# Optimization experiments

Measured on AMD Instinct MI355X. Metric: run time of the kernel, lower is better.

## Reference

```python
import jax, jax.numpy as jnp
from jax import lax
import numpy as np

D_MODEL = 1024
BATCH = 32
SEQ = 2048
DEPTH = 1
DEC_BATCH = 16
DEC_SEQ = 16
PAST_LEN = 4096

CHUNK = 64
HEAD_DIM = 64
H_A = 8
H_B = 8
W_A = H_A * HEAD_DIM
W_B = H_B * HEAD_DIM
BAND_CHUNKS = 8
BAND_PAST = BAND_CHUNKS * CHUNK
BAND_LEN = BAND_PAST + CHUNK
MAX_REL = 128
Q_BLOCK = 128
PLE_DIM = 256
PEER_HEADS = 8
PEER_DK = 128
N_KEYS = 128
N_EXPERTS = N_KEYS * N_KEYS
PEER_TOPK = 16
PEER_TOKEN_BLOCK = 256
RMS_EPS = 1e-6
FORGET_BIAS_INIT = 3.0
IN_W = 3 * W_A + H_A + 3 * W_B + 2 * D_MODEL
IN_SPLITS = [int(s) for s in np.cumsum([W_A, W_A, W_A, H_A, W_B, W_B, W_B, D_MODEL])]


def rms_norm(x, g):
    xf = x.astype(jnp.float32)
    y = xf * lax.rsqrt(jnp.mean(xf * xf, axis=-1, keepdims=True) + RMS_EPS)
    return (y * g.astype(jnp.float32)).astype(x.dtype)


def mixer_projections(h, g_mix, w_in, b_f, qn_a, kn_a, qn_b, kn_b):
    B, T, _ = h.shape
    n1 = rms_norm(h, g_mix)
    z = n1 @ w_in
    qa, ka, va, fl, qb, kb, vb, ga, gb = jnp.split(z, IN_SPLITS, axis=-1)
    qa = rms_norm(qa.reshape(B, T, H_A, HEAD_DIM), qn_a)
    ka = rms_norm(ka.reshape(B, T, H_A, HEAD_DIM), kn_a)
    va = va.reshape(B, T, H_A, HEAD_DIM)
    qb = rms_norm(qb.reshape(B, T, H_B, HEAD_DIM), qn_b)
    kb = rms_norm(kb.reshape(B, T, H_B, HEAD_DIM), kn_b)
    vb = vb.reshape(B, T, H_B, HEAD_DIM)
    log_f = jax.nn.log_sigmoid(fl.astype(jnp.float32) + b_f.astype(jnp.float32))
    return qa, ka, va, log_f, qb, kb, vb, jax.nn.sigmoid(ga), jax.nn.sigmoid(gb)


def forgetting_attention_prompt(q, k, v, log_f):
    B, T, H, Dh = q.shape
    c = jnp.cumsum(log_f, axis=1)
    cT = c.transpose(0, 2, 1)
    nb = T // Q_BLOCK
    qb = q.reshape(B, nb, Q_BLOCK, H, Dh).transpose(1, 0, 2, 3, 4)
    cb = cT.reshape(B, H, nb, Q_BLOCK).transpose(2, 0, 1, 3)
    kpos = jnp.arange(T)
    scale = HEAD_DIM ** -0.5

    def block(args):
        i, qi, ci = args
        s = jnp.einsum('bqhd,bkhd->bhqk', qi, k).astype(jnp.float32) * scale
        s = s + ci[..., None] - cT[:, :, None, :]
        qpos = i * Q_BLOCK + jnp.arange(Q_BLOCK)
        s = jnp.where(kpos[None, :] <= qpos[:, None], s, -jnp.inf)
        p = jax.nn.softmax(s, axis=-1).astype(v.dtype)
        return jnp.einsum('bhqk,bkhd->bqhd', p, v)

    out = lax.map(block, (jnp.arange(nb), qb, cb))
    return out.transpose(1, 0, 2, 3, 4).reshape(B, T, H * Dh)


def forgetting_attention_sample(q, k_new, v_new, logf_new, k_cache, v_cache, logf_cache):
    B, n, H, Dh = q.shape
    P = k_cache.shape[1]
    k = jnp.concatenate([k_cache.astype(k_new.dtype), k_new], axis=1)
    v = jnp.concatenate([v_cache.astype(v_new.dtype), v_new], axis=1)
    c = jnp.cumsum(jnp.concatenate([logf_cache.astype(jnp.float32), logf_new], axis=1), axis=1)
    cT = c.transpose(0, 2, 1)
    s = jnp.einsum('bqhd,bkhd->bhqk', q, k).astype(jnp.float32) * (HEAD_DIM ** -0.5)
    s = s + cT[:, :, P:, None] - cT[:, :, None, :]
    mask = jnp.arange(P + n)[None, :] <= (P + jnp.arange(n))[:, None]
    s = jnp.where(mask, s, -jnp.inf)
    p = jax.nn.softmax(s, axis=-1).astype(v.dtype)
    return jnp.einsum('bhqk,bkhd->bqhd', p, v).reshape(B, n, H * Dh)


def rel_bias_lookup(rel_bias, rel):
    idx = jnp.clip(rel, -MAX_REL, MAX_REL) + MAX_REL
    return rel_bias[:, idx].astype(jnp.float32)


def chunk_band_prompt(q, k, v, rel_bias):
    B, T, H, Dh = q.shape
    nc = T // CHUNK
    kp = jnp.pad(k, ((0, 0), (BAND_PAST, 0), (0, 0), (0, 0)))
    vp = jnp.pad(v, ((0, 0), (BAND_PAST, 0), (0, 0), (0, 0)))
    qc = q.reshape(B, nc, CHUNK, H, Dh).transpose(1, 0, 2, 3, 4)
    i = jnp.arange(CHUNK)
    j = jnp.arange(BAND_LEN)
    bias = rel_bias_lookup(rel_bias, (j[None, :] - BAND_PAST) - i[:, None])
    scale = HEAD_DIM ** -0.5

    def chunk(args):
        c, qi = args
        kb = lax.dynamic_slice_in_dim(kp, c * CHUNK, BAND_LEN, axis=1)
        vb = lax.dynamic_slice_in_dim(vp, c * CHUNK, BAND_LEN, axis=1)
        s = jnp.einsum('bqhd,bkhd->bhqk', qi, kb).astype(jnp.float32) * scale + bias
        s = jnp.where(j >= BAND_PAST - c * CHUNK, s, -jnp.inf)
        p = jax.nn.softmax(s, axis=-1).astype(vb.dtype)
        return jnp.einsum('bhqk,bkhd->bqhd', p, vb)

    out = lax.map(chunk, (jnp.arange(nc), qc))
    return out.transpose(1, 0, 2, 3, 4).reshape(B, T, H * Dh)


def chunk_band_sample(q, k_new, v_new, k_cache, v_cache, rel_bias):
    B, n, H, Dh = q.shape
    L = k_cache.shape[1]
    k = jnp.concatenate([k_cache.astype(k_new.dtype), k_new], axis=1)
    v = jnp.concatenate([v_cache.astype(v_new.dtype), v_new], axis=1)
    i = jnp.arange(n)
    j = jnp.arange(L + n)
    bias = rel_bias_lookup(rel_bias, (j[None, :] - L) - i[:, None])
    s = jnp.einsum('bqhd,bkhd->bhqk', q, k).astype(jnp.float32) * (HEAD_DIM ** -0.5) + bias
    p = jax.nn.softmax(s, axis=-1).astype(v.dtype)
    return jnp.einsum('bhqk,bkhd->bqhd', p, v).reshape(B, n, H * Dh)


def peer_ffn(x, w_q, sub_keys, u, v):
    T, D = x.shape
    pad = (-T) % PEER_TOKEN_BLOCK
    xb = jnp.pad(x, ((0, pad), (0, 0))).reshape(-1, PEER_TOKEN_BLOCK, D)

    def block(xi):
        t = xi.shape[0]
        q = (xi @ w_q).reshape(t, PEER_HEADS, 2, PEER_DK // 2)
        s = jnp.einsum('thpc,hpnc->thpn', q, sub_keys).astype(jnp.float32)
        top_s, top_i = lax.top_k(s, PEER_TOPK)
        cand_s = (top_s[:, :, 0, :, None] + top_s[:, :, 1, None, :]).reshape(t, PEER_HEADS, PEER_TOPK * PEER_TOPK)
        cand_i = (top_i[:, :, 0, :, None] * N_KEYS + top_i[:, :, 1, None, :]).reshape(t, PEER_HEADS, PEER_TOPK * PEER_TOPK)
        best_s, pos = lax.top_k(cand_s, PEER_TOPK)
        idx = jnp.take_along_axis(cand_i, pos, axis=-1)
        g = jax.nn.softmax(best_s, axis=-1)
        hid = jax.nn.gelu(jnp.einsum('thkd,td->thk', u[idx], xi).astype(jnp.float32))
        wgt = (g * hid).astype(xi.dtype)
        return jnp.einsum('thk,thkd->td', wgt, v[idx])

    return lax.map(block, xb).reshape(-1, D)[:T]


def merge_and_channel(h, ya, yb, ga, gb, p_l, w_up_a, w_up_b, w_out, g_ffn, peer_wq, peer_subkeys,
                      peer_u, peer_v, g_ple, w_ple_gate, w_ple_proj):
    merged = ga * (ya @ w_up_a) + gb * (yb @ w_up_b)
    h = h + merged @ w_out
    B, T, D = h.shape
    n2 = rms_norm(h, g_ffn)
    h = h + peer_ffn(n2.reshape(B * T, D), peer_wq, peer_subkeys, peer_u, peer_v).reshape(B, T, D)
    gate = jax.nn.sigmoid(rms_norm(h, g_ple) @ w_ple_gate)
    return h + gate * (p_l @ w_ple_proj)


def setup_inputs(seed: int = 0) -> dict:
    key = jax.random.key(seed)
    ks = jax.random.split(key, 28)
    nrm = lambda k, shape, s=1.0: jax.random.normal(k, shape, jnp.float32) * s
    lb = min(BAND_PAST, PAST_LEN)
    return {
        "x_prompt": nrm(ks[0], (BATCH, SEQ, D_MODEL)),
        "x_sample": nrm(ks[1], (DEC_BATCH, DEC_SEQ, D_MODEL)),
        "cache_a_k": nrm(ks[2], (DEPTH, DEC_BATCH, PAST_LEN, H_A, HEAD_DIM)),
        "cache_a_v": nrm(ks[3], (DEPTH, DEC_BATCH, PAST_LEN, H_A, HEAD_DIM)),
        "cache_a_logf": jax.nn.log_sigmoid(nrm(ks[4], (DEPTH, DEC_BATCH, PAST_LEN, H_A)) + FORGET_BIAS_INIT),
        "cache_b_k": nrm(ks[5], (DEPTH, DEC_BATCH, lb, H_B, HEAD_DIM)),
        "cache_b_v": nrm(ks[6], (DEPTH, DEC_BATCH, lb, H_B, HEAD_DIM)),
        "p_prompt": nrm(ks[7], (DEPTH, BATCH, SEQ, PLE_DIM)),
        "p_sample": nrm(ks[8], (DEPTH, DEC_BATCH, DEC_SEQ, PLE_DIM)),
        "g_mix": 1.0 + nrm(ks[9], (DEPTH, D_MODEL), 0.02),
        "w_in": nrm(ks[10], (DEPTH, D_MODEL, IN_W), D_MODEL ** -0.5),
        "b_f": FORGET_BIAS_INIT + nrm(ks[11], (DEPTH, H_A), 0.1),
        "qn_a": 1.0 + nrm(ks[12], (DEPTH, HEAD_DIM), 0.02),
        "kn_a": 1.0 + nrm(ks[13], (DEPTH, HEAD_DIM), 0.02),
        "qn_b": 1.0 + nrm(ks[14], (DEPTH, HEAD_DIM), 0.02),
        "kn_b": 1.0 + nrm(ks[15], (DEPTH, HEAD_DIM), 0.02),
        "rel_bias_b": nrm(ks[16], (DEPTH, H_B, 2 * MAX_REL + 1), 0.1),
        "w_up_a": nrm(ks[17], (DEPTH, W_A, D_MODEL), W_A ** -0.5),
        "w_up_b": nrm(ks[18], (DEPTH, W_B, D_MODEL), W_B ** -0.5),
        "w_out": nrm(ks[19], (DEPTH, D_MODEL, D_MODEL), D_MODEL ** -0.5),
        "g_ffn": 1.0 + nrm(ks[20], (DEPTH, D_MODEL), 0.02),
        "peer_wq": nrm(ks[21], (DEPTH, D_MODEL, PEER_HEADS * PEER_DK), D_MODEL ** -0.5),
        "peer_subkeys": nrm(ks[22], (DEPTH, PEER_HEADS, 2, N_KEYS, PEER_DK // 2), (PEER_DK // 2) ** -0.5),
        "peer_u": nrm(ks[23], (DEPTH, N_EXPERTS, D_MODEL), D_MODEL ** -0.5),
        "peer_v": nrm(ks[24], (DEPTH, N_EXPERTS, D_MODEL), 0.25),
        "g_ple": 1.0 + nrm(ks[25], (DEPTH, D_MODEL), 0.02),
        "w_ple_gate": nrm(ks[26], (DEPTH, D_MODEL, D_MODEL), D_MODEL ** -0.5),
        "w_ple_proj": nrm(ks[27], (DEPTH, PLE_DIM, D_MODEL), PLE_DIM ** -0.5),
    }


def reference(x_prompt, x_sample, cache_a_k, cache_a_v, cache_a_logf, cache_b_k, cache_b_v, p_prompt, p_sample,
              g_mix, w_in, b_f, qn_a, kn_a, qn_b, kn_b, rel_bias_b, w_up_a, w_up_b, w_out, g_ffn,
              peer_wq, peer_subkeys, peer_u, peer_v, g_ple, w_ple_gate, w_ple_proj):
    hp, hs = x_prompt, x_sample
    akp, avp, afp, bkp, bvp = [], [], [], [], []
    aks, avs, afs, bks, bvs = [], [], [], [], []
    for l in range(DEPTH):
        proj = (g_mix[l], w_in[l], b_f[l], qn_a[l], kn_a[l], qn_b[l], kn_b[l])
        chan = (w_up_a[l], w_up_b[l], w_out[l], g_ffn[l], peer_wq[l], peer_subkeys[l], peer_u[l], peer_v[l],
                g_ple[l], w_ple_gate[l], w_ple_proj[l])
        qa, ka, va, lf, qb, kb, vb, ga, gb = mixer_projections(hp, *proj)
        ya = forgetting_attention_prompt(qa, ka, va, lf)
        yb = chunk_band_prompt(qb, kb, vb, rel_bias_b[l])
        hp = merge_and_channel(hp, ya, yb, ga, gb, p_prompt[l], *chan)
        akp.append(ka); avp.append(va); afp.append(lf)
        bkp.append(kb[:, -BAND_PAST:]); bvp.append(vb[:, -BAND_PAST:])
        qa, ka, va, lf, qb, kb, vb, ga, gb = mixer_projections(hs, *proj)
        ya = forgetting_attention_sample(qa, ka, va, lf, cache_a_k[l], cache_a_v[l], cache_a_logf[l])
        yb = chunk_band_sample(qb, kb, vb, cache_b_k[l], cache_b_v[l], rel_bias_b[l])
        hs = merge_and_channel(hs, ya, yb, ga, gb, p_sample[l], *chan)
        aks.append(ka); avs.append(va); afs.append(lf); bks.append(kb); bvs.append(vb)
    return (hp, hs,
            jnp.stack(akp), jnp.stack(avp), jnp.stack(afp), jnp.stack(bkp), jnp.stack(bvp),
# ... rest of the reference not shown
```

## Files before the change

kernel.hip:

```cpp
#include <hip/hip_runtime.h>
#include <hip/hip_cooperative_groups.h>
#include <cstdio>
namespace cg = cooperative_groups;

typedef unsigned short u16;
typedef unsigned int u32;
typedef short bf16x8 __attribute__((ext_vector_type(8)));
typedef short s16x4 __attribute__((ext_vector_type(4)));
typedef float f32x4 __attribute__((ext_vector_type(4)));
typedef unsigned int u32x4 __attribute__((ext_vector_type(4)));
typedef unsigned int u32x2 __attribute__((ext_vector_type(2)));
typedef __bf16 bf16x2_t __attribute__((ext_vector_type(2)));

#define DI __device__ __forceinline__
#define LAUNDER(x) asm volatile("" : "+v"(x))

constexpr int TP = 65536, TS = 256, TT = TP + TS;
constexpr float LOG2E = 1.4426950408889634f;
constexpr float EPS = 1e-6f;
constexpr float U_SCALE = 1024.f, V_SCALE = 128.f;

constexpr size_t O_AK_P = 67371008, O_AV_P = 100925440, O_AF_P = 134479872, O_BK_P = 135004160,
                 O_BV_P = 143392768, O_AK_S = 151781376, O_AV_S = 151912448, O_AF_S = 152043520,
                 O_BK_S = 152045568, O_BV_S = 152176640;

constexpr size_t SZ_ACT = (size_t)TT * 1024 * 2;
constexpr size_t SZ_HALF = (size_t)TT * 512 * 2;
constexpr size_t W_XB = 0;
constexpr size_t W_QKV = SZ_ACT;
constexpr size_t W_GA = W_QKV + 6 * SZ_HALF;
constexpr size_t W_GB = W_GA + SZ_ACT;
constexpr size_t W_PB = W_GB + SZ_ACT;
constexpr size_t W_WIN = W_PB + (size_t)TT * 256 * 2;
constexpr size_t W_WUPA = W_WIN + (size_t)5120 * 1024 * 2;
constexpr size_t W_WUPB = W_WUPA + 1024 * 512 * 2;
constexpr size_t W_WOUT = W_WUPB + 1024 * 512 * 2;
constexpr size_t W_WQ = W_WOUT + 1024 * 1024 * 2;
constexpr size_t W_WG = W_WQ + 1024 * 1024 * 2;
constexpr size_t W_WPP = W_WG + 1024 * 1024 * 2;
constexpr size_t W_UB = W_WPP + 1024 * 256 * 2;
constexpr size_t W_VB = W_UB + (size_t)16384 * 1024 * 2;
constexpr size_t W_SK = W_VB + (size_t)16384 * 1024 * 2;
constexpr size_t W_RS1 = W_SK + 131072 * 2;
constexpr size_t W_SSQ2 = W_RS1 + (size_t)TT * 4;
constexpr size_t W_RS3 = W_SSQ2 + (size_t)TT * 64;
constexpr size_t W_CUMP = W_RS3 + (size_t)TT * 4;
constexpr size_t W_CUMS = W_CUMP + (size_t)256 * 2048 * 4;
constexpr size_t W_SSQ3 = W_CUMS + (size_t)128 * 4112 * 4 + 1024;
constexpr size_t W_END = W_SSQ3 + (size_t)TT * 8 * 4;
constexpr size_t W_IDX = W_GA;
constexpr size_t W_G = W_GA + (size_t)32 * 1024 * 1024;
constexpr size_t SZ_PH = (size_t)TT * 128 * 2;


struct Params {
  const float *x_p, *x_s, *cak, *cav, *caf, *cbk, *cbv, *p_p, *p_s, *g_mix, *w_in, *b_f, *qn_a, *kn_a,
      *qn_b, *kn_b, *relb, *w_up_a, *w_up_b, *w_out, *g_ffn, *peer_wq, *peer_sk, *peer_u, *peer_v, *g_ple,
      *w_gate, *w_proj;
  float* out;
  char* ws;
};

constexpr int SMEM_BYTES = 128 * 129 * 4 + 2 * 64 * 17 * 4 + 256;

DI u16* ph_slice(char* ws, int x) { return (u16*)(ws + W_XB + (size_t)x * SZ_PH); }
DI u16 f2bf(float x) { return __builtin_bit_cast(u16, (__bf16)x); }
DI float bf2f(u16 h) { return __uint_as_float(((u32)h) << 16); }
DI u32 pack2(float a, float b) { bf16x2_t v = {(__bf16)a, (__bf16)b}; return __builtin_bit_cast(u32, v); }
DI float wave_sum(float v) {
#pragma unroll
  for (int o = 32; o; o >>= 1) v += __shfl_xor(v, o);
  return v;
}
DI f32x4 mfma16(bf16x8 a, bf16x8 b, f32x4 c) { return __builtin_amdgcn_mfma_f32_16x16x32_bf16(a, b, c, 0, 0, 0); }
DI float sigmoidf_(float x) { return 1.f / (1.f + __expf(-x)); }
DI u32 mono(float x) { u32 u = __float_as_uint(x); u32 m = (u32)((int)u >> 31) | 0x80000000u; return u ^ m; }
DI float unmono(u32 k) { u32 m = ((k >> 31) - 1u) | 0x80000000u; return __uint_as_float(k ^ m); }
DI void insert16(u32 (&L)[16], u32 x) {
#pragma unroll
  for (int s = 0; s < 16; s++) { u32 mx = max(L[s], x); x = min(L[s], x); L[s] = mx; }
}
DI float gelu_tanh(float x) {
  float u = 0.7978845608028654f * (x + 0.044715f * x * x * x);
  float t = 1.f - 2.f / (1.f + __expf(2.f * u));
  return 0.5f * x * (1.f + t);
}

constexpr int GSTR = 72;
constexpr int GBUF = 2 * 128 * GSTR;
constexpr int RS_OFF = 2 * GBUF * 2;
DI void gemm_compute(const u16* As, const u16* Bs, f32x4 (&acc)[4][4], int wm, int wn, int r, int quad) {
#pragma unroll
  for (int ks = 0; ks < 2; ks++) {
    bf16x8 af[4], bfr[4];
#pragma unroll
    for (int mi = 0; mi < 4; mi++) af[mi] = *(const bf16x8*)(As + (wm * 64 + mi * 16 + r) * GSTR + ks * 32 + quad * 8);
#pragma unroll
    for (int ni = 0; ni < 4; ni++) bfr[ni] = *(const bf16x8*)(Bs + (wn * 64 + ni * 16 + r) * GSTR + ks * 32 + quad * 8);
#pragma unroll
    for (int mi = 0; mi < 4; mi++)
#pragma unroll
      for (int ni = 0; ni < 4; ni++) acc[mi][ni] = mfma16(af[mi], bfr[ni], acc[mi][ni]);
    if (ks == 0) __builtin_amdgcn_sched_barrier(0);
  }
}
DI void gemm_mainloop(const u16* __restrict__ A, int lda, const u16* __restrict__ B, int ldb, int K, u16* smem,
                      f32x4 (&acc)[4][4]) {
  const int tid = threadIdx.x, lane = tid & 63, w = tid >> 6, wm = w >> 1, wn = w & 1, r = lane & 15, quad = lane >> 4;
  u16* As0 = smem;
  u16* Bs0 = smem + 128 * GSTR;
  u16* As1 = smem + GBUF;
  u16* Bs1 = As1 + 128 * GSTR;
  u32x4 r0a[4], r0b[4], r1a[4], r1b[4];
  const int lrow = tid >> 3, lch = tid & 7;
  const u16* ap = A + (size_t)lrow * lda + lch * 8;
  const u16* bp = B + (size_t)lrow * ldb + lch * 8;
  const int lo = lrow * GSTR + lch * 8;
  const int nk = K >> 6, km = nk - 1;
  const int krot = 0;
#define KOFF(kt) ((((kt) + krot) & km) * 64)
#pragma unroll
  for (int i = 0; i < 4; i++) {
    r0a[i] = *(const u32x4*)(ap + (size_t)i * 32 * lda + KOFF(0));
    r0b[i] = *(const u32x4*)(bp + (size_t)i * 32 * ldb + KOFF(0));
  }
#pragma unroll
  for (int i = 0; i < 4; i++) {
    r1a[i] = *(const u32x4*)(ap + (size_t)i * 32 * lda + KOFF(1));
    r1b[i] = *(const u32x4*)(bp + (size_t)i * 32 * ldb + KOFF(1));
  }
  __syncthreads();
#pragma unroll 1
  for (int kt = 0; kt < nk - 2; kt += 2) {
#pragma unroll
    for (int i = 0; i < 4; i++) {
      *(u32x4*)(As0 + lo + i * 32 * GSTR) = r0a[i];
      *(u32x4*)(Bs0 + lo + i * 32 * GSTR) = r0b[i];
    }
    __syncthreads();
    {
      const int ko = KOFF(kt + 2);
#pragma unroll
      for (int i = 0; i < 4; i++) {
        r0a[i] = *(const u32x4*)(ap + (size_t)i * 32 * lda + ko);
        r0b[i] = *(const u32x4*)(bp + (size_t)i * 32 * ldb + ko);
      }
    }
    gemm_compute(As0, Bs0, acc, wm, wn, r, quad);
#pragma unroll
    for (int i = 0; i < 4; i++) {
      *(u32x4*)(As1 + lo + i * 32 * GSTR) = r1a[i];
      *(u32x4*)(Bs1 + lo + i * 32 * GSTR) = r1b[i];
    }
    __syncthreads();
    {
      const int ko = KOFF(kt + 3);
#pragma unroll
      for (int i = 0; i < 4; i++) {
        r1a[i] = *(const u32x4*)(ap + (size_t)i * 32 * lda + ko);
        r1b[i] = *(const u32x4*)(bp + (size_t)i * 32 * ldb + ko);
      }
    }
    gemm_compute(As1, Bs1, acc, wm, wn, r, quad);
  }
#pragma unroll
  for (int i = 0; i < 4; i++) {
    *(u32x4*)(As0 + lo + i * 32 * GSTR) = r0a[i];
    *(u32x4*)(Bs0 + lo + i * 32 * GSTR) = r0b[i];
  }
  __syncthreads();
  gemm_compute(As0, Bs0, acc, wm, wn, r, quad);
#pragma unroll
  for (int i = 0; i < 4; i++) {
    *(u32x4*)(As1 + lo + i * 32 * GSTR) = r1a[i];
    *(u32x4*)(Bs1 + lo + i * 32 * GSTR) = r1b[i];
  }
  __syncthreads();
  gemm_compute(As1, Bs1, acc, wm, wn, r, quad);
#undef KOFF
}

DI void zero_acc(f32x4 (&acc)[4][4]) {
#pragma unroll
  for (int i = 0; i < 4; i++)
#pragma unroll
    for (int j = 0; j < 4; j++) acc[i][j] = (f32x4){0.f, 0.f, 0.f, 0.f};
}

constexpr int CSTR = 132;
DI void stage_acc(const f32x4 (&acc)[4][4], float* Cs) {
  const int tid = threadIdx.x, lane = tid & 63, w = tid >> 6, wm = w >> 1, wn = w & 1, r = lane & 15, quad = lane >> 4;
  __syncthreads();
#pragma unroll
  for (int mi = 0; mi < 4; mi++)
#pragma unroll
    for (int ni = 0; ni < 4; ni++)
#pragma unroll
      for (int j = 0; j < 4; j++) Cs[(wm * 64 + mi * 16 + quad * 4 + j) * CSTR + wn * 64 + ni * 16 + r] = acc[mi][ni][j];
  __syncthreads();
}
DI u32x2 pack4(f32x4 v) { return (u32x2){pack2(v.x, v.y), pack2(v.z, v.w)}; }
DI f32x4 unpack4(u32x2 p) {
// ... 88 lines not shown
      if (u < T_SQ) { transpose_tile(P.w_gate, 1024, 1024, P.g_ple, (u16*)(ws + W_WG), (u / 16) * 64, (u % 16) * 64, (u % 16) * 64, tile); continue; }
      u -= T_SQ;
      transpose_tile(P.w_proj, 1024, 256, nullptr, (u16*)(ws + W_WPP), (u / 16) * 64, (u % 16) * 64, (u % 16) * 64, tile);
    }
  }
  {
    constexpr int U_UB = 4096, U_VB = 4096, U_SK = 32, U_PP = 4096, U_PS = 16;
    constexpr int NU = U_UB + U_VB + U_SK + U_PP + U_PS;
    for (int t = blockIdx.x; t < NU; t += gridDim.x) {
      int u = t;
      if (u < U_UB) { conv_unit_fp8(P.peer_u, (unsigned char*)(ws + W_UB), (size_t)u * 4096, P.g_ffn, U_SCALE); continue; }
      u -= U_UB;
      if (u < U_VB) { conv_unit_fp8(P.peer_v, (unsigned char*)(ws + W_VB), (size_t)u * 4096, nullptr, V_SCALE); continue; }
      u -= U_VB;
      if (u < U_SK) { conv_unit(P.peer_sk, (u16*)(ws + W_SK), (size_t)u * 4096, nullptr); continue; }
      u -= U_SK;
      if (u < U_PP) { conv_unit(P.p_p, (u16*)(ws + W_PB), (size_t)u * 4096, nullptr); continue; }
      u -= U_PP;
      conv_unit(P.p_s, (u16*)(ws + W_PB) + (size_t)TP * 256, (size_t)u * 4096, nullptr);
    }
  }
  {
    float* wfl = (float*)smem;
    __syncthreads();
    for (int i = tid; i < 8192; i += 256) {
      int k = i >> 3, h = i & 7;
      wfl[h * 1024 + k] = P.g_mix[k] * P.w_in[(size_t)k * 5128 + 1536 + h];
    }
    __syncthreads();
    u16* XB = (u16*)(ws + W_XB);
    float* RS1 = (float*)(ws + W_RS1);
    for (int t = blockIdx.x * 4 + w; t < TT; t += gridDim.x * 4) {
      const float* xr = t < TP ? P.x_p + (size_t)t * 1024 : P.x_s + (size_t)(t - TP) * 1024;
      f32x4 v[4];
#pragma unroll
      for (int i = 0; i < 4; i++) v[i] = *(const f32x4*)(xr + i * 256 + lane * 4);
      float ss = 0.f;
#pragma unroll
      for (int i = 0; i < 4; i++) ss += v[i][0] * v[i][0] + v[i][1] * v[i][1] + v[i][2] * v[i][2] + v[i][3] * v[i][3];
      float dots[8];
#pragma unroll
      for (int h = 0; h < 8; h++) {
        float d = 0.f;
#pragma unroll
        for (int i = 0; i < 4; i++) {
          f32x4 wv = *(const f32x4*)(wfl + h * 1024 + i * 256 + lane * 4);
          d += v[i][0] * wv[0] + v[i][1] * wv[1] + v[i][2] * wv[2] + v[i][3] * wv[3];
        }
        dots[h] = d;
      }
      ss = wave_sum(ss);
#pragma unroll
      for (int h = 0; h < 8; h++) dots[h] = wave_sum(dots[h]);
      float rs = rsqrtf(ss * (1.f / 1024.f) + EPS);
#pragma unroll
      for (int i = 0; i < 4; i++)
        *(u32x2*)(XB + (size_t)t * 1024 + i * 256 + lane * 4) = (u32x2){pack2(v[i][0], v[i][1]), pack2(v[i][2], v[i][3])};
      if (lane == 0) RS1[t] = rs;
      float myd = dots[0];
#pragma unroll
      for (int h = 1; h < 8; h++) myd = (lane == h) ? dots[h] : myd;
      if (lane < 8) {
        float z = rs * myd + P.b_f[lane];
        float lf = fminf(z, 0.f) - log1pf(expf(-fabsf(z)));
        float* o = t < TP ? P.out + O_AF_P + (size_t)t * 8 : P.out + O_AF_S + (size_t)(t - TP) * 8;
        o[lane] = lf;
      }
    }
  }
}

DI void phase1_scans(const Params& P) {
  const int lane = threadIdx.x & 63;
  const int gw = blockIdx.x * 4 + (threadIdx.x >> 6), nw = gridDim.x * 4;
  float* CUMP = (float*)(P.ws + W_CUMP);
  float* CUMS = (float*)(P.ws + W_CUMS);
  for (int row = gw; row < 384; row += nw) {
    float carry = 0.f;
    if (row < 256) {
      int b = row >> 3, h = row & 7;
      const float* src = P.out + O_AF_P + (size_t)b * 2048 * 8 + h;
      for (int p0 = 0; p0 < 2048; p0 += 64) {
        float v = src[(size_t)(p0 + lane) * 8];
#pragma unroll
        for (int o = 1; o < 64; o <<= 1) { float n = __shfl_up(v, o); if (lane >= o) v += n; }
        v += carry;
        CUMP[(size_t)row * 2048 + p0 + lane] = v * LOG2E;
        carry = __shfl(v, 63);
      }
    } else {
      int rr = row - 256;
      int b = rr >> 3, h = rr & 7;
      const float* src = P.caf + (size_t)b * 4096 * 8 + h;
      for (int p0 = 0; p0 < 4096; p0 += 64) {
        float v = src[(size_t)(p0 + lane) * 8];
#pragma unroll
        for (int o = 1; o < 64; o <<= 1) { float n = __shfl_up(v, o); if (lane >= o) v += n; }
        v += carry;
        CUMS[(size_t)rr * 4112 + p0 + lane] = v * LOG2E;
        carry = __shfl(v, 63);
      }
      {
        float v = lane < 16 ? P.out[O_AF_S + (size_t)(b * 16 + lane) * 8 + h] : 0.f;
#pragma unroll
        for (int o = 1; o < 64; o <<= 1) { float n = __shfl_up(v, o); if (lane >= o) v += n; }
        v += carry;
        if (lane < 16) CUMS[(size_t)rr * 4112 + 4096 + lane] = v * LOG2E;
      }
    }
  }
}

DI void phase1_tile(const Params& P, int mt, int nt, char* smem) {
  const int tid = threadIdx.x, lane = tid & 63, w = tid >> 6, wm = w >> 1, wn = w & 1, r = lane & 15, quad = lane >> 4;
  const int m0 = mt * 128, n0 = nt * 128;
  char* ws = P.ws;
  f32x4 acc[4][4];
  zero_acc(acc);
  gemm_mainloop((const u16*)(ws + W_XB) + (size_t)m0 * 1024, 1024, (const u16*)(ws + W_WIN) + (size_t)n0 * 1024, 1024, 1024,
                (u16*)smem, acc);
  float* Cs = (float*)smem;
  stage_acc(acc, Cs);
  const bool sample = m0 >= TP;
  const int c4 = tid & 31, rsub = tid >> 5;
  const float* RS1 = (const float*)(ws + W_RS1) + m0;
  if (n0 < 3072) {
    const int seg = n0 >> 9, hc = n0 & 511;
    const bool normed = (seg != 2 && seg != 5);
    const float* gain = seg == 0 ? P.qn_a : seg == 1 ? P.kn_a : seg == 3 ? P.qn_b : P.kn_b;
    const float qs = (seg == 0 || seg == 3) ? 0.125f * LOG2E : 1.f;
    f32x4 gn = (f32x4){1.f, 1.f, 1.f, 1.f};
    if (normed) gn = *(const f32x4*)(gain + (c4 & 15) * 4) * qs;
    u16* dp = (u16*)(ws + W_QKV + (size_t)seg * SZ_HALF) + (size_t)m0 * 512 + hc + c4 * 4;
    float* op = nullptr;
    if (seg == 1 || seg == 2) {
      op = sample ? P.out + (seg == 1 ? O_AK_S : O_AV_S) + (size_t)(m0 - TP) * 512 : P.out + (seg == 1 ? O_AK_P : O_AV_P) + (size_t)m0 * 512;
    } else if (seg == 4 || seg == 5) {
      if (sample) op = P.out + (seg == 4 ? O_BK_S : O_BV_S) + (size_t)(m0 - TP) * 512;
      else if ((m0 & 2047) >= 1536) op = P.out + (seg == 4 ? O_BK_P : O_BV_P) + ((size_t)(m0 >> 11) * 512 + ((m0 & 2047) - 1536)) * 512;
    }
    if (op) op += hc + c4 * 4;
#pragma unroll 4
    for (int p = 0; p < 16; p++) {
      const int row = p * 8 + rsub;
      f32x4 v = *(const f32x4*)(Cs + row * CSTR + c4 * 4) * RS1[row];
      if (normed) {
        float ss = v.x * v.x + v.y * v.y + v.z * v.z + v.w * v.w;
        ss += __shfl_xor(ss, 1);
        ss += __shfl_xor(ss, 2);
        ss += __shfl_xor(ss, 4);
        ss += __shfl_xor(ss, 8);
        v = v * gn * rsqrtf(ss * (1.f / 64.f) + EPS);
      }
      __builtin_nontemporal_store(pack4(v), (u32x2*)(dp + (size_t)row * 512));
      if (op) __builtin_nontemporal_store(v, (f32x4*)(op + (size_t)row * 512));
    }
  } else {
    u16* dp = (n0 < 4096 ? (u16*)(ws + W_GA) + (n0 - 3072) : (u16*)(ws + W_GB) + (n0 - 4096)) + (size_t)m0 * 1024 + c4 * 4;
#pragma unroll 4
    for (int p = 0; p < 16; p++) {
      const int row = p * 8 + rsub;
      f32x4 v = *(const f32x4*)(Cs + row * CSTR + c4 * 4) * RS1[row];
      v = (f32x4){sigmoidf_(v.x), sigmoidf_(v.y), sigmoidf_(v.z), sigmoidf_(v.w)};
      __builtin_nontemporal_store(pack4(v), (u32x2*)(dp + (size_t)row * 1024));
    }
  }
}

constexpr int ASTR = 72;
constexpr int ASTAGE = 2 * 64 * ASTR * 2 + 256;
constexpr int TAB_OFF = 2 * ASTAGE;
struct AttnState { f32x4 o[4]; float m, l; };

DI s16x4 tr_read(const u16* p) {
  return __builtin_amdgcn_ds_read_tr16_b64_v4i16((__attribute__((address_space(3))) s16x4*)(p));
}

template <int MODE>
DI void attn_step(const u16* Ks, const u16* Vs, const bf16x8 (&qf)[2], AttnState& st, int kpos0, int qpos, int qlim,
                  float cq, const float* cum, const float* tab, bool domask) {
  const int lane = threadIdx.x & 63, r = lane & 15, quad = lane >> 4;
  const bool farband = (MODE == 1) && (kpos0 + 31 - (qpos - r) <= -128);
  f32x4 s[2];
#pragma unroll
  for (int t = 0; t < 2; t++) {
    f32x4 a4 = (f32x4){0.f, 0.f, 0.f, 0.f};
#pragma unroll
    for (int ks = 0; ks < 2; ks++) {
      bf16x8 kf = *(const bf16x8*)(Ks + (t * 16 + r) * ASTR + ks * 32 + quad * 8);
      a4 = mfma16(kf, qf[ks], a4);
    }
    s[t] = a4;
  }
#pragma unroll
  for (int t = 0; t < 2; t++) {
    const int kb = kpos0 + t * 16 + quad * 4;
    if (MODE == 0) {
      f32x4 c4 = *(const f32x4*)(cum + kb);
#pragma unroll
      for (int j = 0; j < 4; j++) s[t][j] += cq - c4[j];
    } else if (farband) {
      const float b0 = tab[0];
#pragma unroll
      for (int j = 0; j < 4; j++) s[t][j] += b0;
    } else {
#pragma unroll
      for (int j = 0; j < 4; j++) {
        int rel = kb + j - qpos;
        rel = min(max(rel, -128), 128) + 128;
        s[t][j] += tab[rel];
      }
    }
    if (domask) {
#pragma unroll
      for (int j = 0; j < 4; j++)
        if (kb + j > qlim) s[t][j] = -1e30f;
    }
  }
  float p[8];
  float ls = 0.f;
#pragma unroll
  for (int t = 0; t < 2; t++)
#pragma unroll
    for (int j = 0; j < 4; j++) { p[t * 4 + j] = __builtin_amdgcn_exp2f(s[t][j]); ls += p[t * 4 + j]; }
  st.l += ls;
  u32x4 pk = (u32x4){pack2(p[0], p[1]), pack2(p[2], p[3]), pack2(p[4], p[5]), pack2(p[6], p[7])};
  bf16x8 pf = __builtin_bit_cast(bf16x8, pk);
  const int qq = (lane & 15) >> 2, pp = lane & 3;
#pragma unroll
  for (int dt = 0; dt < 4; dt++) {
    s16x4 lo = tr_read(Vs + (quad * 4 + qq) * ASTR + dt * 16 + pp * 4);
    s16x4 hi = tr_read(Vs + (16 + quad * 4 + qq) * ASTR + dt * 16 + pp * 4);
    bf16x8 vf = __builtin_shufflevector(lo, hi, 0, 1, 2, 3, 4, 5, 6, 7);
    st.o[dt] = mfma16(vf, pf, st.o[dt]);
  }
}

template <int MODE>
DI void attn_prompt_item(const Params& P, char* smem, int b, int h, int qt, float bound) {
  const int tid = threadIdx.x, lane = tid & 63, w = tid >> 6, r = lane & 15, quad = lane >> 4;
  char* ws = P.ws;
  const u16* Q = (const u16*)(ws + W_QKV + (size_t)(MODE == 0 ? 0 : 3) * SZ_HALF);
  const u16* Kg = (const u16*)(ws + W_QKV + (size_t)(MODE == 0 ? 1 : 4) * SZ_HALF);
  const u16* Vg = (const u16*)(ws + W_QKV + (size_t)(MODE == 0 ? 2 : 5) * SZ_HALF);
  u16* Y = (u16*)(ws + W_XB + (size_t)(MODE == 0 ? 0 : 1) * SZ_HALF);
  float* tab = (float*)(smem + TAB_OFF);
  __syncthreads();
  if (MODE == 1) {
    for (int i = tid; i < 257; i += 256) tab[i] = P.relb[h * 257 + i] * LOG2E - bound;
  }
  const int q0 = qt * 64;
  const int qpos = q0 + w * 16 + r;
  const size_t tokq = (size_t)b * 2048 + qpos;
  bf16x8 qf[2];
#pragma unroll
  for (int ks = 0; ks < 2; ks++) qf[ks] = *(const bf16x8*)(Q + tokq * 512 + h * 64 + ks * 32 + quad * 8);
  const float* cum = (const float*)(ws + W_CUMP) + (size_t)(b * 8 + h) * 2048;
  const float cq = MODE == 0 ? cum[qpos] - bound : 0.f;
  AttnState st;
#pragma unroll
  for (int dt = 0; dt < 4; dt++) st.o[dt] = (f32x4){0.f, 0.f, 0.f, 0.f};
  st.m = 0.f;
  st.l = 0.f;
  const int kt_lo = MODE == 0 ? 0 : max(0, qt - 8), kt_hi = qt;
  u32x4 rk[2], rv[2];
  f32x4 rc = (f32x4){0.f, 0.f, 0.f, 0.f};
  const int lkey = tid >> 3, lch = tid & 7;
  const u16* kp = Kg + ((size_t)b * 2048 + lkey) * 512 + h * 64 + lch * 8;
  const u16* vp = Vg + ((size_t)b * 2048 + lkey) * 512 + h * 64 + lch * 8;
  const int lofs = lkey * ASTR + lch * 8;
#pragma unroll
  for (int i = 0; i < 2; i++) {
    rk[i] = *(const u32x4*)(kp + (size_t)(kt_lo * 64 + i * 32) * 512);
    rv[i] = *(const u32x4*)(vp + (size_t)(kt_lo * 64 + i * 32) * 512);
  }
  if (MODE == 0 && tid < 16) rc = *(const f32x4*)(cum + kt_lo * 64 + tid * 4);
  {
    u16* Ks = (u16*)(smem + (kt_lo & 1) * ASTAGE);
    u16* Vs = Ks + 64 * ASTR;
#pragma unroll
    for (int i = 0; i < 2; i++) {
      *(u32x4*)(Ks + lofs + i * 32 * ASTR) = rk[i];
      *(u32x4*)(Vs + lofs + i * 32 * ASTR) = rv[i];
    }
    if (MODE == 0 && tid < 16) *(f32x4*)((float*)(Vs + 64 * ASTR) + tid * 4) = rc;
  }
  __syncthreads();
#pragma unroll 1
  for (int kt = kt_lo; kt <= kt_hi; kt++) {
    const int ktn = min(kt + 1, kt_hi);
#pragma unroll
    for (int i = 0; i < 2; i++) {
      rk[i] = *(const u32x4*)(kp + (size_t)(ktn * 64 + i * 32) * 512);
      rv[i] = *(const u32x4*)(vp + (size_t)(ktn * 64 + i * 32) * 512);
    }
    if (MODE == 0 && tid < 16) rc = *(const f32x4*)(cum + ktn * 64 + tid * 4);
    const u16* Ks = (const u16*)(smem + (kt & 1) * ASTAGE);
    const u16* Vs = Ks + 64 * ASTR;
    const float* cl = (const float*)(Vs + 64 * ASTR) - kt * 64;
    const bool diag = (MODE == 0) && (kt == qt);
#pragma unroll
    for (int half = 0; half < 2; half++) {
      const int kpos0 = kt * 64 + half * 32;
      if (diag && kpos0 > q0 + w * 16 + 15) continue;
      attn_step<MODE>(Ks + half * 32 * ASTR, Vs + half * 32 * ASTR, qf, st, kpos0, qpos, qpos, cq, cl, tab, diag);
    }
    if (kt < kt_hi) {
      u16* Kn = (u16*)(smem + ((kt + 1) & 1) * ASTAGE);
      u16* Vn = Kn + 64 * ASTR;
#pragma unroll
      for (int i = 0; i < 2; i++) {
        *(u32x4*)(Kn + lofs + i * 32 * ASTR) = rk[i];
        *(u32x4*)(Vn + lofs + i * 32 * ASTR) = rv[i];
      }
      if (MODE == 0 && tid < 16) *(f32x4*)((float*)(Vn + 64 * ASTR) + tid * 4) = rc;
    }
    __syncthreads();
// ... 475 lines not shown
  u32x4 xA0 = *(const u32x4*)(H1B + (size_t)t0 * 1024), xA1 = *(const u32x4*)(H1B + (size_t)t0 * 1024 + 8);
#pragma unroll 1
  for (int i = 0; i < n; i += 2) {
    gather_rows(RB, U8, lofs, eB0, eB1);
    const u32x4 xB0 = *(const u32x4*)(H1B + (size_t)t1 * 1024), xB1 = *(const u32x4*)(H1B + (size_t)t1 * 1024 + 8);
    const int t2 = TOK(i + 2);
    eA0 = *(const u32x4*)(IDX + (size_t)t2 * 128);
    eA1 = *(const u32x4*)(IDX + (size_t)t2 * 128 + 8);
    b1_compute(RA, xA0, xA1, PH + (size_t)t0 * 128, c, true);
    gather_rows(RA, U8, lofs, eA0, eA1);
    xA0 = *(const u32x4*)(H1B + (size_t)t2 * 1024);
    xA1 = *(const u32x4*)(H1B + (size_t)t2 * 1024 + 8);
    const int t3 = TOK(i + 3);
    eB0 = *(const u32x4*)(IDX + (size_t)t3 * 128);
    eB1 = *(const u32x4*)(IDX + (size_t)t3 * 128 + 8);
    b1_compute(RB, xB0, xB1, PH + (size_t)t1 * 128, c, i + 1 < n);
    t0 = t2;
    t1 = t3;
  }
}

DI void phase6w(const Params& P) {
  const int lane = threadIdx.x & 63;
  const int gw = blockIdx.x * 4 + (threadIdx.x >> 6), nw = gridDim.x * 4;
  char* ws = P.ws;
  float* G = (float*)(ws + W_G);
  const float* SSQ2 = (const float*)(ws + W_SSQ2);
  for (int t = gw; t < TT; t += nw) {
    float ssq = lane < 8 ? SSQ2[(size_t)t * 16 + lane] : 0.f;
    float h0 = 0.f, h1v = 0.f;
    {
      const u16* ph = (const u16*)(ws + W_XB) + (size_t)t * 128 + lane;
#pragma unroll
      for (int xs = 0; xs < 8; xs++) { h0 += bf2f(ph[(size_t)xs * (SZ_PH / 2)]); h1v += bf2f(ph[(size_t)xs * (SZ_PH / 2) + 64]); }
    }
    const float g0 = G[(size_t)t * 128 + lane];
    const float g1 = G[(size_t)t * 128 + 64 + lane];
    const float rs2 = rsqrtf(wave_sum(ssq) * (1.f / 1024.f) + EPS);
    const float w0 = g0 * gelu_tanh(rs2 * (1.f / U_SCALE) * h0) * (1.f / V_SCALE);
    const float w1 = g1 * gelu_tanh(rs2 * (1.f / U_SCALE) * h1v) * (1.f / V_SCALE);
    u16* wrow = (u16*)(G + (size_t)t * 128);
    wrow[(lane & 7) * 16 + (lane >> 3)] = f2bf(w0);
    wrow[(lane & 7) * 16 + 8 + (lane >> 3)] = f2bf(w1);
  }
}

DI void b2_compute(const RowSet& R, u32x4 w0, u32x4 w1, u16* hb, float* sq, int g, int lane, bool valid) {
  const u32 hraw = *(const u32*)hb;
  const u32 wv[8] = {w0.x, w0.y, w0.z, w0.w, w1.x, w1.y, w1.z, w1.w};
  float o[16];
#pragma unroll
  for (int i = 0; i < 16; i++) o[i] = 0.f;
#pragma unroll
  for (int i = 0; i < 16; i++) {
    u32 r0 = R.r[i].x, r1 = R.r[i].y, r2 = R.r[i].z, r3 = R.r[i].w;
    asm volatile("" : "+v"(r0), "+v"(r1), "+v"(r2), "+v"(r3) : "v"(o[0]), "v"(o[15]));
    const float wgt = (i & 1) ? __uint_as_float(wv[i >> 1] & 0xffff0000u) : __uint_as_float(wv[i >> 1] << 16);
    axpy4_fp8(r0, wgt, o[0], o[1], o[2], o[3]);
    axpy4_fp8(r1, wgt, o[4], o[5], o[6], o[7]);
    axpy4_fp8(r2, wgt, o[8], o[9], o[10], o[11]);
    axpy4_fp8(r3, wgt, o[12], o[13], o[14], o[15]);
  }
#pragma unroll
  for (int i = 0; i < 8; i++) { float keep = (g & 4) ? o[i + 8] : o[i]; float send = (g & 4) ? o[i] : o[i + 8]; o[i] = keep + __shfl_xor(send, 32); }
#pragma unroll
  for (int i = 0; i < 4; i++) { float keep = (g & 2) ? o[i + 4] : o[i]; float send = (g & 2) ? o[i] : o[i + 4]; o[i] = keep + __shfl_xor(send, 16); }
#pragma unroll
  for (int i = 0; i < 2; i++) { float keep = (g & 1) ? o[i + 2] : o[i]; float send = (g & 1) ? o[i] : o[i + 2]; o[i] = keep + __shfl_xor(send, 8); }
  const float a0 = __uint_as_float(hraw << 16) + o[0], a1 = __uint_as_float(hraw & 0xffff0000u) + o[1];
  const float ss = wave_sum(a0 * a0 + a1 * a1);
  if (valid) {
    *(u32*)hb = pack2(a0, a1);
    if (lane == 0) *sq = ss;
  }
}
DI void phase6b2(const Params& P) {
  const int lane = threadIdx.x & 63, g = lane >> 3, c = lane & 7, w = threadIdx.x >> 6;
  const int x = blockIdx.x & 7;
  const int wg = (blockIdx.x >> 3) * 4 + w, nwg = (gridDim.x >> 3) * 4;
  char* ws = P.ws;
  const int col = x * 128 + c * 16 + 2 * (g & 1) + 4 * ((g >> 1) & 1) + 8 * ((g >> 2) & 1);
  u16* H1B = (u16*)(ws + W_QKV + SZ_ACT) + col;
  const unsigned char* V8 = (const unsigned char*)(ws + W_VB) + ((size_t)x << 21);
  const u32 lofs = c * 16;
  const u16* IDX = (const u16*)(ws + W_IDX) + g * 16;
  const u16* WG = (const u16*)(ws + W_G) + g * 16;
  float* SSQ3 = (float*)(ws + W_SSQ3) + x;
  const int n = (TT - wg + nwg - 1) / nwg;
  int t0 = TOK(0), t1 = TOK(1);
  u32x4 eA0 = *(const u32x4*)(IDX + (size_t)t0 * 128), eA1 = *(const u32x4*)(IDX + (size_t)t0 * 128 + 8);
  u32x4 eB0 = *(const u32x4*)(IDX + (size_t)t1 * 128), eB1 = *(const u32x4*)(IDX + (size_t)t1 * 128 + 8);
  RowSet RA, RB;
  gather_rows(RA, V8, lofs, eA0, eA1);
  u32x4 wA0 = *(const u32x4*)(WG + (size_t)t0 * 256), wA1 = *(const u32x4*)(WG + (size_t)t0 * 256 + 8);
#pragma unroll 1
  for (int i = 0; i < n; i += 2) {
    gather_rows(RB, V8, lofs, eB0, eB1);
    const u32x4 wB0 = *(const u32x4*)(WG + (size_t)t1 * 256), wB1 = *(const u32x4*)(WG + (size_t)t1 * 256 + 8);
    const int t2 = TOK(i + 2);
    eA0 = *(const u32x4*)(IDX + (size_t)t2 * 128);
    eA1 = *(const u32x4*)(IDX + (size_t)t2 * 128 + 8);
    b2_compute(RA, wA0, wA1, H1B + (size_t)t0 * 1024, SSQ3 + (size_t)t0 * 8, g, lane, true);
    gather_rows(RA, V8, lofs, eA0, eA1);
    wA0 = *(const u32x4*)(WG + (size_t)t2 * 256);
    wA1 = *(const u32x4*)(WG + (size_t)t2 * 256 + 8);
    const int t3 = TOK(i + 3);
    eB0 = *(const u32x4*)(IDX + (size_t)t3 * 128);
    eB1 = *(const u32x4*)(IDX + (size_t)t3 * 128 + 8);
    b2_compute(RB, wB0, wB1, H1B + (size_t)t1 * 1024, SSQ3 + (size_t)t1 * 8, g, lane, i + 1 < n);
    t0 = t2;
    t1 = t3;
  }
#undef TOK
}

DI void phase7_tile(const Params& P, int mt, int nt, char* smem) {
  const int tid = threadIdx.x, lane = tid & 63, w = tid >> 6, wm = w >> 1, wn = w & 1, r = lane & 15, quad = lane >> 4;
  const int m0 = mt * 128, n0 = nt * 128;
  char* ws = P.ws;
  const u16* H2B = (const u16*)(ws + W_QKV + SZ_ACT);
  const u16* PB = (const u16*)(ws + W_PB);
  const float* SSQ3 = (const float*)(ws + W_SSQ3);
  float* rs_s = (float*)(smem + RS_OFF);
  __syncthreads();
  if (tid < 128) {
    float q = 0.f;
#pragma unroll
    for (int i = 0; i < 8; i++) q += SSQ3[(size_t)(m0 + tid) * 8 + i];
    rs_s[tid] = rsqrtf(q * (1.f / 1024.f) + EPS);
  }
  u16* PJ = (u16*)(ws + W_QKV);
  f32x4 acc[4][4];
  zero_acc(acc);
  gemm_mainloop(PB + (size_t)m0 * 256, 256, (const u16*)(ws + W_WPP) + (size_t)n0 * 256, 256, 256, (u16*)smem, acc);
  float* Cs = (float*)smem;
  const int c4 = tid & 31, rsub = tid >> 5;
  const size_t tofs = (size_t)m0 * 1024 + n0 + c4 * 4;
  stage_acc(acc, Cs);
#pragma unroll 4
  for (int p = 0; p < 16; p++) {
    const int row = p * 8 + rsub;
    *(u32x2*)(PJ + tofs + (size_t)row * 1024) = pack4(*(const f32x4*)(Cs + row * CSTR + c4 * 4));
  }
  zero_acc(acc);
  gemm_mainloop(H2B + (size_t)m0 * 1024, 1024, (const u16*)(ws + W_WG) + (size_t)n0 * 1024, 1024, 1024, (u16*)smem, acc);
  stage_acc(acc, Cs);
#pragma unroll 4
  for (int p = 0; p < 16; p++) {
    const int row = p * 8 + rsub;
    const f32x4 v = *(const f32x4*)(Cs + row * CSTR + c4 * 4) * rs_s[row];
    const f32x4 pj = unpack4(*(const u32x2*)(PJ + tofs + (size_t)row * 1024));
    const f32x4 h2 = unpack4(*(const u32x2*)(H2B + tofs + (size_t)row * 1024));
    const f32x4 gate = (f32x4){sigmoidf_(v.x), sigmoidf_(v.y), sigmoidf_(v.z), sigmoidf_(v.w)};
    __builtin_nontemporal_store(h2 + gate * pj, (f32x4*)(P.out + tofs + (size_t)row * 1024));
  }
}

#define GEMM_TILES(NT, FN)                                                              \
  {                                                                                     \
    for (int t = blockIdx.x; t < 2 * (NT); t += gridDim.x) FN(P, 512 + t / (NT), t % (NT), smem); \
    const int x_ = blockIdx.x & 7, bpx_ = gridDim.x >> 3;                               \
    constexpr int NG_ = (NT) / 8;                                                       \
    for (int s_ = blockIdx.x >> 3; s_ < 64 * 8 * NG_; s_ += bpx_) {                     \
      const int R_ = s_ >> 6, q_ = s_ & 63;                                             \
      const int mg_ = R_ / NG_, ng_ = R_ % NG_;                                         \
      FN(P, ((mg_ * 8 + (q_ >> 3)) << 3) + x_, ng_ * 8 + (q_ & 7), smem);               \
    }                                                                                   \
  }

__global__ void __launch_bounds__(256, 2) fwd_megakernel(Params P) {
  __shared__ __attribute__((aligned(16))) char smem[SMEM_BYTES];
  cg::grid_group grid = cg::this_grid();
  phase0(P, smem);
  grid.sync();
  phase1_scans(P);
  GEMM_TILES(40, phase1_tile)
  grid.sync();
  phase2(P, smem);
  grid.sync();
  GEMM_TILES(8, phase3_tile)
  grid.sync();
  GEMM_TILES(8, phase4_tile)
  grid.sync();
  GEMM_TILES(8, phase5_tile)
  grid.sync();
  for (int t = blockIdx.x; t < TT / 64; t += gridDim.x) phase6a_unit(P, t, smem);
  grid.sync();
  phase6b1(P);
  grid.sync();
  phase6w(P);
  grid.sync();
  phase6b2(P);
  grid.sync();
  GEMM_TILES(8, phase7_tile)
}

extern "C" void kernel_launch(void* const* d_in, const int* in_sizes, int n_in, void* d_out, int out_size, void* d_ws,
                              size_t ws_size, hipStream_t stream) {
  static int grid_blocks = 0;
  if (!grid_blocks) {
    int dev = 0, cus = 0, per_cu = 0;
    hipGetDevice(&dev);
    hipDeviceGetAttribute(&cus, hipDeviceAttributeMultiprocessorCount, dev);
    hipOccupancyMaxActiveBlocksPerMultiprocessor(&per_cu, fwd_megakernel, 256, 0);
    if (per_cu > 2) per_cu = 2;
    if (per_cu < 1) per_cu = 1;
    grid_blocks = cus * per_cu;
  }
  if (ws_size < W_END) { fprintf(stderr, "workspace too small: %zu < %zu\n", ws_size, (size_t)W_END); return; }
  Params p{};
  const float** pf = (const float**)&p;
  for (int i = 0; i < 28; i++) pf[i] = (const float*)d_in[i];
  p.out = (float*)d_out;
  p.ws = (char*)d_ws;
  void* args[] = {&p};
  hipError_t e = hipLaunchCooperativeKernel((void*)fwd_megakernel, dim3(grid_blocks), dim3(256), args, 0, stream);
  if (e != hipSuccess) fprintf(stderr, "cooperative launch failed: %s (grid %d)\n", hipGetErrorString(e), grid_blocks);
}
```

Measured before the change: 5.169 ms.

## Replace cooperative grid syncs with hierarchical per-XCC atomic barriers

Swaps most cg grid.sync calls for a custom two-level barrier. Blocks first count arrivals on a per-XCC counter, and the last arriver on each XCC bumps a global counter that all blocks spin on. A census taken at kernel start sets how many blocks sit on each XCC, and the host zeroes the barrier area before each launch. Nontemporal stores are also replaced with plain stores so that written data stays cached for the next phases. The custom barrier has a spin-count escape hatch that could silently break ordering if it ever trips.

```diff
diff --git a/kernel.hip b/kernel.hip
--- a/kernel.hip
+++ b/kernel.hip
@@ -47,7 +47,10 @@
 constexpr size_t W_CUMP = W_RS3 + (size_t)TT * 4;
 constexpr size_t W_CUMS = W_CUMP + (size_t)256 * 2048 * 4;
 constexpr size_t W_SSQ3 = W_CUMS + (size_t)128 * 4112 * 4 + 1024;
-constexpr size_t W_END = W_SSQ3 + (size_t)TT * 8 * 4;
+constexpr size_t W_BAR = W_SSQ3 + (size_t)TT * 8 * 4;
+constexpr int BAR_SLOT = 17 * 64;
+constexpr size_t BAR_BYTES = (size_t)(16 * BAR_SLOT + 16 * 64) * 4;
+constexpr size_t W_END = W_BAR + BAR_BYTES;
 constexpr size_t W_IDX = W_GA;
 constexpr size_t W_G = W_GA + (size_t)32 * 1024 * 1024;
 constexpr size_t SZ_PH = (size_t)TT * 128 * 2;
@@ -442,8 +445,8 @@
         ss += __shfl_xor(ss, 8);
         v = v * gn * rsqrtf(ss * (1.f / 64.f) + EPS);
       }
-      __builtin_nontemporal_store(pack4(v), (u32x2*)(dp + (size_t)row * 512));
-      if (op) __builtin_nontemporal_store(v, (f32x4*)(op + (size_t)row * 512));
+      *(u32x2*)(dp + (size_t)row * 512) = pack4(v);
+      if (op) *(f32x4*)(op + (size_t)row * 512) = v;
     }
   } else {
     u16* dp = (n0 < 4096 ? (u16*)(ws + W_GA) + (n0 - 3072) : (u16*)(ws + W_GB) + (n0 - 4096)) + (size_t)m0 * 1024 + c4 * 4;
@@ -452,7 +455,7 @@
       const int row = p * 8 + rsub;
       f32x4 v = *(const f32x4*)(Cs + row * CSTR + c4 * 4) * RS1[row];
       v = (f32x4){sigmoidf_(v.x), sigmoidf_(v.y), sigmoidf_(v.z), sigmoidf_(v.w)};
-      __builtin_nontemporal_store(pack4(v), (u32x2*)(dp + (size_t)row * 1024));
+      *(u32x2*)(dp + (size_t)row * 1024) = pack4(v);
     }
   }
 }
@@ -1234,7 +1237,7 @@
     const f32x4 pj = unpack4(*(const u32x2*)(PJ + tofs + (size_t)row * 1024));
     const f32x4 h2 = unpack4(*(const u32x2*)(H2B + tofs + (size_t)row * 1024));
     const f32x4 gate = (f32x4){sigmoidf_(v.x), sigmoidf_(v.y), sigmoidf_(v.z), sigmoidf_(v.w)};
-    __builtin_nontemporal_store(h2 + gate * pj, (f32x4*)(P.out + tofs + (size_t)row * 1024));
+    *(f32x4*)(P.out + tofs + (size_t)row * 1024) = h2 + gate * pj;
   }
 }
 
@@ -1250,30 +1253,68 @@
     }                                                                                   \
   }
 
+DI unsigned xcc_id() { return (unsigned)__builtin_amdgcn_s_getreg((3 << 11) | 20) & 0xFu; }
+DI void grid_barrier(unsigned* bar, int k, const unsigned* st) {
+  asm volatile("s_waitcnt vmcnt(0)" ::: "memory");
+  __syncthreads();
+  if (threadIdx.x == 0) {
+    const unsigned nloc = st[0], nx = st[1], x = st[2];
+    unsigned* slot = bar + k * BAR_SLOT;
+    const unsigned old = __hip_atomic_fetch_add(slot + x * 64, 1u, __ATOMIC_RELAXED, __HIP_MEMORY_SCOPE_AGENT);
+    if (old + 1u == nloc) {
+      __builtin_amdgcn_fence(__ATOMIC_RELEASE, "agent");
+      asm volatile("s_waitcnt vmcnt(0)" ::: "memory");
+      __hip_atomic_fetch_add(slot + 16 * 64, 1u, __ATOMIC_RELAXED, __HIP_MEMORY_SCOPE_AGENT);
+    }
+    unsigned spins = 0;
+    while (__hip_atomic_load(slot + 16 * 64, __ATOMIC_RELAXED, __HIP_MEMORY_SCOPE_AGENT) < nx) {
+      __builtin_amdgcn_s_sleep(1);
+      if (++spins > (1u << 24)) break;
+    }
+    __builtin_amdgcn_fence(__ATOMIC_ACQUIRE, "agent");
+    asm volatile("s_waitcnt vmcnt(0)" ::: "memory");
+  }
+  __syncthreads();
+}
+
 __global__ void __launch_bounds__(256, 2) fwd_megakernel(Params P) {
   __shared__ __attribute__((aligned(16))) char smem[SMEM_BYTES];
   cg::grid_group grid = cg::this_grid();
+  unsigned* bar = (unsigned*)(P.ws + W_BAR);
+  __shared__ unsigned bst[4];
+  unsigned* census = bar + 16 * BAR_SLOT;
+  if (threadIdx.x == 0) {
+    bst[2] = xcc_id();
+    __hip_atomic_fetch_add(census + bst[2] * 64, 1u, __ATOMIC_RELAXED, __HIP_MEMORY_SCOPE_AGENT);
+  }
   phase0(P, smem);
   grid.sync();
+  if (threadIdx.x == 0) {
+    unsigned nx = 0;
+    for (int j = 0; j < 16; j++) nx += __hip_atomic_load(census + j * 64, __ATOMIC_RELAXED, __HIP_MEMORY_SCOPE_AGENT) ? 1u : 0u;
+    bst[0] = __hip_atomic_load(census + bst[2] * 64, __ATOMIC_RELAXED, __HIP_MEMORY_SCOPE_AGENT);
+    bst[1] = nx;
+  }
+  __syncthreads();
   phase1_scans(P);
   GEMM_TILES(40, phase1_tile)
-  grid.sync();
+  grid_barrier(bar, 0, bst);
   phase2(P, smem);
-  grid.sync();
+  grid_barrier(bar, 1, bst);
   GEMM_TILES(8, phase3_tile)
-  grid.sync();
+  grid_barrier(bar, 2, bst);
   GEMM_TILES(8, phase4_tile)
-  grid.sync();
+  grid_barrier(bar, 3, bst);
   GEMM_TILES(8, phase5_tile)
-  grid.sync();
+  grid_barrier(bar, 4, bst);
   for (int t = blockIdx.x; t < TT / 64; t += gridDim.x) phase6a_unit(P, t, smem);
-  grid.sync();
+  grid_barrier(bar, 5, bst);
   phase6b1(P);
-  grid.sync();
+  grid_barrier(bar, 6, bst);
   phase6w(P);
-  grid.sync();
+  grid_barrier(bar, 7, bst);
   phase6b2(P);
-  grid.sync();
+  grid_barrier(bar, 8, bst);
   GEMM_TILES(8, phase7_tile)
 }
 
@@ -1295,6 +1336,7 @@
   for (int i = 0; i < 28; i++) pf[i] = (const float*)d_in[i];
   p.out = (float*)d_out;
   p.ws = (char*)d_ws;
+  hipMemsetAsync((char*)d_ws + W_BAR, 0, BAR_BYTES, stream);
   void* args[] = {&p};
   hipError_t e = hipLaunchCooperativeKernel((void*)fwd_megakernel, dim3(grid_blocks), dim3(256), args, 0, stream);
   if (e != hipSuccess) fprintf(stderr, "cooperative launch failed: %s (grid %d)\n", hipGetErrorString(e), grid_blocks);
```

After: 4.906 ms. -5.1%, faster.
